# Optimization experiments

Hardware: AMD Instinct MI355X
Metric: run time of the kernel (lower is better)

The kernel has to match this reference:

```python
"""Two-layer interleaved hybrid decoder trunk with adaLN conditioning.

Layer i uses token mixer (i mod 2): 0 = stick-breaking attention, 1 = Griffin RG-LRU recurrent block.
Each layer runs: half-step SwiGLU FFN -> token mixer -> half-step SwiGLU FFN (macaron). Each sub-layer is
pre-RMSNorm'd and modulated by a per-sequence conditioning vector c through adaLN shift / scale / gate.
The trunk ends with one RMSNorm.

Inputs:  x (BATCH, SEQ, D_MODEL) float32, c (BATCH, D_MODEL) float32, plus learned parameters.
Output:  (BATCH, SEQ, D_MODEL).
"""
import jax, jax.numpy as jnp
from jax import lax

D_MODEL = 1024
BATCH = 8
SEQ = 2048
DEPTH = 2

N_MIXERS = 2
SB_HEADS = 16
SB_HEAD_DIM = D_MODEL // SB_HEADS
Q_BLOCK = 128
D_RNN = (D_MODEL * 5) // 4
LRU_BLOCKS = 10
LRU_BLOCK_W = D_RNN // LRU_BLOCKS
CONV_W = 4
LRU_C = 8.0
D_FF = ((8 * D_MODEL // 3 + 127) // 128) * 128
N_SUB = 3
MACARON_W = 0.5
EPS = 1e-6
N_SB_LAYERS = (DEPTH + 1) // 2
N_LRU_LAYERS = DEPTH // 2


def rmsnorm(x, g):
    xf = x.astype(jnp.float32)
    inv = lax.rsqrt(jnp.mean(xf * xf, axis=-1, keepdims=True) + EPS)
    return (xf * inv).astype(x.dtype) * g


def sublayer_input(x, g, mod_j):
    shift, scale, gate = mod_j[:, 0], mod_j[:, 1], mod_j[:, 2]
    h = rmsnorm(x, g) * (1 + scale[:, None, :]) + shift[:, None, :]
    return h, (1 + gate)[:, None, :]


def swiglu(h, w_gu, w_down):
    g, u = jnp.split(h @ w_gu, 2, axis=-1)
    return (jax.nn.silu(g) * u) @ w_down


def stick_breaking_attention(h, w_qkv, w_o):
    B, S, _ = h.shape
    qkv = (h @ w_qkv).reshape(B, S, 3, SB_HEADS, SB_HEAD_DIM)
    qkv = jnp.transpose(qkv, (2, 0, 3, 1, 4)).astype(jnp.float32)
    q = qkv[0] * (SB_HEAD_DIM ** -0.5)
    k, v = qkv[1], qkv[2]
    outs = []
    for blk in range(S // Q_BLOCK):
        t0 = blk * Q_BLOCK
        L = t0 + Q_BLOCK
        z = jnp.einsum('bhqd,bhkd->bhqk', q[:, :, t0:L], k[:, :, :L])
        t_idx = t0 + jnp.arange(Q_BLOCK)
        s_idx = jnp.arange(L)
        mask = s_idx[None, :] < t_idx[:, None]
        log_keep = jnp.where(mask, jax.nn.log_sigmoid(-z), 0.0)
        later = lax.cumsum(log_keep, axis=3, reverse=True) - log_keep
        w = jnp.where(mask, jnp.exp(jax.nn.log_sigmoid(z) + later), 0.0)
        outs.append(jnp.einsum('bhqk,bhkd->bhqd', w, v[:, :, :L]))
    o = jnp.concatenate(outs, axis=2)
    o = jnp.transpose(o, (0, 2, 1, 3)).reshape(B, S, D_MODEL).astype(h.dtype)
    return o @ w_o


def _lin_rec_combine(left, right):
    a1, b1 = left
    a2, b2 = right
    return a1 * a2, a2 * b1 + b2


def rglru_block(h, w_in, conv_w, conv_b, w_r, b_r, w_i, b_i, lam, w_out):
    B, S, _ = h.shape
    gate, xb = jnp.split(h @ w_in, 2, axis=-1)
    xp = jnp.pad(xb, ((0, 0), (CONV_W - 1, 0), (0, 0)))
    xc = conv_b + xp[:, 0:S] * conv_w[0]
    for tap in range(1, CONV_W):
        xc = xc + xp[:, tap:tap + S] * conv_w[tap]
    xblk = xc.reshape(B, S, LRU_BLOCKS, LRU_BLOCK_W)
    r = jax.nn.sigmoid(jnp.einsum('bsnk,nkj->bsnj', xblk, w_r).reshape(B, S, D_RNN) + b_r)
    i = jax.nn.sigmoid(jnp.einsum('bsnk,nkj->bsnj', xblk, w_i).reshape(B, S, D_RNN) + b_i)
    log_a = -LRU_C * r.astype(jnp.float32) * jax.nn.softplus(-lam.astype(jnp.float32))
    a = jnp.exp(log_a)
    b = jnp.sqrt(-jnp.expm1(2.0 * log_a)) * (i * xc).astype(jnp.float32)
    _, hs = lax.associative_scan(_lin_rec_combine, (a, b), axis=1)
    y = jax.nn.gelu(gate) * hs.astype(h.dtype)
    return y @ w_out


def setup_inputs(seed: int = 0) -> dict:
    key = jax.random.key(seed)
    ks = jax.random.split(key, 24)
    D = D_MODEL
    f32 = jnp.float32
    nrm = lambda k, shape, s: jax.random.normal(k, shape, f32) * s
    x = nrm(ks[0], (BATCH, SEQ, D), 1.0)
    c = nrm(ks[1], (BATCH, D), 1.0)
    mod_w = nrm(ks[2], (DEPTH, D, N_SUB * 3 * D), 0.2 * D ** -0.5)
    mod_b = nrm(ks[3], (DEPTH, N_SUB * 3 * D), 0.05)
    norm_g = 1.0 + nrm(ks[4], (DEPTH, N_SUB, D), 0.02)
    ffn_w_gu = nrm(ks[5], (DEPTH, 2, D, 2 * D_FF), D ** -0.5)
    ffn_w_down = nrm(ks[6], (DEPTH, 2, D_FF, D), D_FF ** -0.5)
    sb_w_qkv = nrm(ks[7], (N_SB_LAYERS, D, 3 * D), D ** -0.5)
    sb_w_o = nrm(ks[8], (N_SB_LAYERS, D, D), D ** -0.5)
    lru_w_in = nrm(ks[9], (N_LRU_LAYERS, D, 2 * D_RNN), D ** -0.5)
    lru_conv_w = nrm(ks[10], (N_LRU_LAYERS, CONV_W, D_RNN), CONV_W ** -0.5)
    lru_conv_b = nrm(ks[11], (N_LRU_LAYERS, D_RNN), 0.02)
    lru_w_r = nrm(ks[12], (N_LRU_LAYERS, LRU_BLOCKS, LRU_BLOCK_W, LRU_BLOCK_W), LRU_BLOCK_W ** -0.5)
    lru_b_r = nrm(ks[13], (N_LRU_LAYERS, D_RNN), 0.1)
    lru_w_i = nrm(ks[14], (N_LRU_LAYERS, LRU_BLOCKS, LRU_BLOCK_W, LRU_BLOCK_W), LRU_BLOCK_W ** -0.5)
    lru_b_i = nrm(ks[15], (N_LRU_LAYERS, D_RNN), 0.1)
    a_c = jax.random.uniform(ks[16], (N_LRU_LAYERS, D_RNN), f32, 0.9, 0.999)
    a0 = a_c ** (1.0 / LRU_C)
    lru_lambda = jnp.log(a0) - jnp.log1p(-a0)
    lru_w_out = nrm(ks[17], (N_LRU_LAYERS, D_RNN, D), D_RNN ** -0.5)
    final_norm_g = 1.0 + nrm(ks[18], (D,), 0.02)
    return {"x": x, "c": c, "mod_w": mod_w, "mod_b": mod_b, "norm_g": norm_g,
            "ffn_w_gu": ffn_w_gu, "ffn_w_down": ffn_w_down,
            "sb_w_qkv": sb_w_qkv, "sb_w_o": sb_w_o,
            "lru_w_in": lru_w_in, "lru_conv_w": lru_conv_w, "lru_conv_b": lru_conv_b,
            "lru_w_r": lru_w_r, "lru_b_r": lru_b_r, "lru_w_i": lru_w_i, "lru_b_i": lru_b_i,
            "lru_lambda": lru_lambda, "lru_w_out": lru_w_out, "final_norm_g": final_norm_g}


def reference(x, c, mod_w, mod_b, norm_g, ffn_w_gu, ffn_w_down, sb_w_qkv, sb_w_o,
              lru_w_in, lru_conv_w, lru_conv_b, lru_w_r, lru_b_r, lru_w_i, lru_b_i,
              lru_lambda, lru_w_out, final_norm_g):
    B = x.shape[0]
    c_act = jax.nn.silu(c)
    for layer in range(DEPTH):
        mod = (c_act @ mod_w[layer] + mod_b[layer]).reshape(B, N_SUB, 3, D_MODEL)
        h, g = sublayer_input(x, norm_g[layer, 0], mod[:, 0])
        x = x + MACARON_W * g * swiglu(h, ffn_w_gu[layer, 0], ffn_w_down[layer, 0])
        h, g = sublayer_input(x, norm_g[layer, 1], mod[:, 1])
        j = layer // N_MIXERS
        if layer % N_MIXERS == 0:
            y = stick_breaking_attention(h, sb_w_qkv[j], sb_w_o[j])
        else:
            y = rglru_block(h, lru_w_in[j], lru_conv_w[j], lru_conv_b[j], lru_w_r[j], lru_b_r[j],
                            lru_w_i[j], lru_b_i[j], lru_lambda[j], lru_w_out[j])
        x = x + g * y
        h, g = sublayer_input(x, norm_g[layer, 2], mod[:, 2])
        x = x + MACARON_W * g * swiglu(h, ffn_w_gu[layer, 1], ffn_w_down[layer, 1])
    return rmsnorm(x, final_norm_g)
```

## Files before the change

kernel.hip:

```cpp
#include <hip/hip_runtime.h>
#include <hip/hip_bf16.h>
#include <cstdio>
#include <cstdint>
#include <cmath>

#ifndef PROBE_DUP
#define PROBE_DUP 0
#endif
#ifndef MK_ONE_LAUNCH
#define MK_ONE_LAUNCH 1
#endif

constexpr int BATCH = 8, SEQ = 2048, D = 1024, M = BATCH * SEQ, FF = 2816, NGU = 2 * FF, NQKV = 3 * D, DR = 1280, NIN = 2 * DR, NMOD = 9 * D, NH = 16, HD = 64;
constexpr float RMS_EPS = 1e-6f;
constexpr float LOG2E = 1.4426950408889634f;

__device__ __forceinline__ int opaque_tid() { int t = threadIdx.x; asm volatile("" : "+v"(t)); return t; }


namespace pg8 {
#define PG8_LAS __attribute__((address_space(3)))
typedef unsigned short bf16_t;
typedef short bf16x8 __attribute__((ext_vector_type(8)));
typedef float f32x4 __attribute__((ext_vector_type(4)));
// ... 276 lines not shown

__device__ __forceinline__ void sb_weights(f32x16& p0, f32x16& p1, float& carry, int hi, int qk, bool diag) {
    f32x16 k0v, k1v;
#pragma unroll
    for (int r = 0; r < 16; ++r) {
        const float e0 = __builtin_amdgcn_exp2f(__builtin_fminf(p0[r], 64.f)), e1 = __builtin_amdgcn_exp2f(__builtin_fminf(p1[r], 64.f));
        float kp0 = __builtin_amdgcn_rcpf(1.0f + e0), kp1 = __builtin_amdgcn_rcpf(1.0f + e1);
        float sg0 = e0 * kp0, sg1 = e1 * kp1;
        if (diag) { const int kk = crow(r, hi); if (kk >= qk) { kp0 = 1.f; sg0 = 0.f; } if (kk + 32 >= qk) { kp1 = 1.f; sg1 = 0.f; } }
        k0v[r] = kp0; k1v[r] = kp1; p0[r] = sg0; p1[r] = sg1;
    }
    float R = carry;
#define SBA_GROUP(P, KV, g) do { \
        const float q2 = KV[4 * (g) + 3], q1 = q2 * KV[4 * (g) + 2], q0 = q1 * KV[4 * (g) + 1], gp = q0 * KV[4 * (g)]; \
        const unsigned own = __float_as_uint(gp); auto rr = __builtin_amdgcn_permlane32_swap(own, own, false, false); \
        const float other = __uint_as_float(rr[0] ^ rr[1] ^ own), pairp = __uint_as_float(rr[0]) * __uint_as_float(rr[1]); \
        const float rin = hi ? R : R * other; \
        P[4 * (g) + 3] *= rin; P[4 * (g) + 2] *= rin * q2; P[4 * (g) + 1] *= rin * q1; P[4 * (g)] *= rin * q0; \
        R *= pairp; } while (0)
    SBA_GROUP(p1, k1v, 3); SBA_GROUP(p1, k1v, 2); SBA_GROUP(p1, k1v, 1); SBA_GROUP(p1, k1v, 0);
    SBA_GROUP(p0, k0v, 3); SBA_GROUP(p0, k0v, 2); SBA_GROUP(p0, k0v, 1); SBA_GROUP(p0, k0v, 0);
#undef SBA_GROUP
    carry = R;
}

__device__ __forceinline__ void attn_unit(int b, int h, int qb, const bf16* Q, const bf16* K, const bf16* V, bf16* O, __attribute__((address_space(3))) char* shm) {
    const int tid = opaque_tid(), lane = tid & 63, r32 = lane & 31, hi = lane >> 5; const int wid = __builtin_amdgcn_readfirstlane(tid >> 6);
    const long rowbase = (long)b * SEQ; const int q0 = qb * QB;
    const bf16* Qw = Q + (rowbase + q0 + wid * QBLK) * DM + h * HD;
    const bf16* Kh = K + rowbase * DM + h * HD, * Vh = V + rowbase * DM + h * HD;
    const unsigned lds0 = (unsigned)(uintptr_t)shm;
    const bf16* ksrc = Kh + (long)lane * DM + wid * 8;
    const bf16* vsrc = Vh + (long)(16 * (wid & 3) + (lane >> 2)) * DM + (wid >> 2) * 32 + (lane & 3) * 8;
    const unsigned kdst = lds0 + LDS_K + wid * 1024, vdst = lds0 + LDS_V + wid * 1024;
#define SBA_DMA_K(t, slot) glds16(ksrc + (long)(t) * KVBLK * DM, (unsigned)__builtin_amdgcn_readfirstlane(kdst + (slot)))
#define SBA_DMA_V(t, slot) glds16(vsrc + (long)(t) * KVBLK * DM, (unsigned)__builtin_amdgcn_readfirstlane(vdst + (slot)))
    const int vb0 = (int)(lds0 + LDS_V) + ((lane >> 4) & 1) * 32 + (lane & 3) * 8 + (4 * hi + ((lane & 15) >> 2)) * 64;
    const lds_cptr shm3 = (lds_cptr)shm;
    const int NT = (q0 + QB) / KVBLK;
    SBA_DMA_K(NT - 1, 0); SBA_DMA_V(NT - 1, 0);
    bf16x8 qr[4];
#pragma unroll
    for (int d0 = 0; d0 < 4; ++d0) qr[d0] = *reinterpret_cast<const bf16x8*>(&Qw[(long)r32 * DM + d0 * 16 + hi * 8]);
    f32x16 o[2]; o[0] = f32x16{}; o[1] = f32x16{};
    float carry = 1.0f;
    const int qw0 = q0 + wid * QBLK;
    int slot = 0;
    for (int t = NT - 1; t >= 0; --t) {
        SBA_WAIT_BAR();
        if (t > 0) { SBA_DMA_K(t - 1, slot ^ SLOTB); SBA_DMA_V(t - 1, slot ^ SLOTB); }
        if (64 * t <= qw0) {
            f32x16 p0, p1;
            qkt(p0, p1, shm3 + LDS_K + slot, qr, r32, hi);
            sb_weights(p0, p1, carry, hi, qw0 + r32 - 64 * t, 64 * t + 64 > qw0);
            u32x4 pw0, pw1, pw2, pw3;
            pw0 = (u32x4){cvtpk_s(p0[0], p0[1]), cvtpk_s(p0[2], p0[3]), cvtpk_s(p0[4], p0[5]), cvtpk_s(p0[6], p0[7])};
            pw1 = (u32x4){cvtpk_s(p0[8], p0[9]), cvtpk_s(p0[10], p0[11]), cvtpk_s(p0[12], p0[13]), cvtpk_s(p0[14], p0[15])};
            pw2 = (u32x4){cvtpk_s(p1[0], p1[1]), cvtpk_s(p1[2], p1[3]), cvtpk_s(p1[4], p1[5]), cvtpk_s(p1[6], p1[7])};
            pw3 = (u32x4){cvtpk_s(p1[8], p1[9]), cvtpk_s(p1[10], p1[11]), cvtpk_s(p1[12], p1[13]), cvtpk_s(p1[14], p1[15])};
            __builtin_amdgcn_sched_barrier(0);
            pv(o, vb0 + slot, __builtin_bit_cast(bf16x8, pw0), __builtin_bit_cast(bf16x8, pw1), __builtin_bit_cast(bf16x8, pw2), __builtin_bit_cast(bf16x8, pw3));
        }
        slot ^= SLOTB;
    }
    bf16* Ow = O + (rowbase + q0 + wid * QBLK) * DM + h * HD;
    { __attribute__((address_space(3))) bf16* stg = (__attribute__((address_space(3))) bf16*)(shm3 + LDS_OST) + wid * 2048;
#pragma unroll
      for (int r = 0; r < 16; ++r) { const int orow = crow(r, hi);
#pragma unroll
        for (int d0 = 0; d0 < 2; ++d0) { const unsigned pk = cvtpk_s(o[d0][r], 0.f); stg[orow * 64 + d0 * 32 + r32] = (bf16)(pk & 0xffffu); } }
      asm volatile("s_waitcnt lgkmcnt(0)" ::: "memory");
#pragma unroll
      for (int i = 0; i < 4; ++i) { const int row = i * 8 + (lane >> 3), ch = lane & 7; const u32x4 v = *(const __attribute__((address_space(3))) u32x4*)(stg + row * 64 + ch * 8); *(u32x4*)(Ow + (long)row * DM + ch * 8) = v; } }
    asm volatile("s_waitcnt lgkmcnt(0)\n\ts_barrier" ::: "memory");
#undef SBA_DMA_K
#undef SBA_DMA_V
}
#undef SBA_WAIT_BAR
}

#define GAS __attribute__((address_space(1)))
#define LAS __attribute__((address_space(3)))
typedef unsigned short bf16;
typedef unsigned v4u __attribute__((ext_vector_type(4)));
typedef unsigned v2u __attribute__((ext_vector_type(2)));
typedef float f32x4 __attribute__((ext_vector_type(4)));
typedef short bf16x8 __attribute__((ext_vector_type(8)));
typedef GAS unsigned gu32;
#define RLX_AGENT __ATOMIC_RELAXED, __HIP_MEMORY_SCOPE_AGENT
#define LDS_WAIT() asm volatile("s_waitcnt lgkmcnt(0)" ::: "memory")
#define VM_WAIT() asm volatile("s_waitcnt vmcnt(0)" ::: "memory")
constexpr int NWAVES = 8;

constexpr size_t MiB = 1u << 20;
constexpr size_t WS_CTL = 0, CTL_ZERO_BYTES = 1 * MiB;
constexpr size_t WS_MOD = 1 * MiB;
constexpr size_t WS_SA = 2 * MiB, WS_SB = 3 * MiB;
constexpr size_t WS_WGU = 4 * MiB;
constexpr size_t WS_WDN = 48 * MiB;
constexpr size_t WS_WQKV = 70 * MiB, WS_WO = 76 * MiB, WS_WIN = 78 * MiB, WS_WOUT = 83 * MiB, WS_WRI = 86 * MiB;
constexpr size_t WS_XN = 88 * MiB;
constexpr size_t WS_OV = 120 * MiB;
constexpr size_t WS_ACT = WS_OV, WS_QO = WS_OV, WS_K = WS_OV + 32 * MiB, WS_V = WS_OV + 64 * MiB, WS_GG = WS_OV, WS_XB = WS_OV + 40 * MiB;
constexpr size_t WS_END = 240 * MiB;
constexpr size_t WS_SCR = 256 * MiB, WS_SCR_END = 320 * MiB;
static_assert(WS_WGU + 4 * (size_t)NGU * D * 2 <= WS_WDN && WS_WDN + 4 * (size_t)D * FF * 2 <= WS_WQKV && WS_WQKV + (size_t)NQKV * D * 2 <= WS_WO && WS_WO + (size_t)D * D * 2 <= WS_WIN &&
              WS_WIN + (size_t)NIN * D * 2 <= WS_WOUT && WS_WOUT + (size_t)D * DR * 2 <= WS_WRI && WS_WRI + 10 * 256 * 128 * 2 <= WS_XN && WS_XN + (size_t)M * D * 2 <= WS_OV &&
              WS_ACT + (size_t)M * FF * 2 <= WS_END && WS_V + (size_t)M * D * 2 <= WS_END && WS_XB + (size_t)M * DR * 4 <= WS_END && WS_GG + (size_t)M * DR * 2 <= WS_XB, "d_ws map");
constexpr int CW_BAR = 4096;

constexpr int RING_OFF = 0, RING_BYTES = 131072;
constexpr int LDS_BYTES = 155648;
constexpr int MISC_OFF = LDS_BYTES - 256;

__device__ __forceinline__ unsigned f2bf(float f) { unsigned u = __builtin_bit_cast(unsigned, f); return (u + 0x7fffu + ((u >> 16) & 1u)) >> 16; }
__device__ __forceinline__ unsigned pk2(float lo, float hi) { return f2bf(lo) | (f2bf(hi) << 16); }
__device__ __forceinline__ float bf2f(unsigned short b) { return __builtin_bit_cast(float, (unsigned)b << 16); }

#define XB_TMO      128
#define XB_XCNT(j)  (256  + 64 * (j))
#define XB_XSUB(j)  (1280 + 64 * (j))
#define XB_XGEN(j)  (2304 + 64 * (j))
#define XB_TOP      3328
#define XB_TOPGEN   3392
#define XCD_BAR_WORDS 3456
#define XB_SPIN_CAP (1u << 18)
__device__ __forceinline__ unsigned xb_ld(unsigned* p)              { return __hip_atomic_load(p, __ATOMIC_RELAXED, __HIP_MEMORY_SCOPE_AGENT); }
__device__ __forceinline__ unsigned xb_add(unsigned* p, unsigned v) { return __hip_atomic_fetch_add(p, v, __ATOMIC_RELAXED, __HIP_MEMORY_SCOPE_AGENT); }
__device__ __forceinline__ unsigned xb_xcc_id() { return (unsigned)__builtin_amdgcn_s_getreg((3 << 11) | 20) & 0xFu; }
#define XB_SPIN(cond, bar) do { unsigned _sp = 0; while (cond) { __builtin_amdgcn_s_sleep(1); \
    if ((++_sp & 255u) == 0u) { if (xb_ld(&(bar)[XB_TMO])) break; if (_sp > XB_SPIN_CAP) { atomicAdd(&(bar)[XB_TMO], 1u); break; } } } } while (0)
struct XcdBarrier { unsigned* bar; unsigned x; volatile LAS unsigned* st; };
__device__ __forceinline__ XcdBarrier xcd_barrier_post(unsigned* bar, volatile LAS unsigned* st) {
    XcdBarrier b; b.bar = bar; b.x = xb_xcc_id(); b.st = st;
    if (threadIdx.x == 0) (void)xb_add(&bar[XB_XCNT(b.x)], 1u);
    return b;
}
__device__ __forceinline__ void xcd_barrier_complete(unsigned* bar, unsigned x, unsigned& nloc, unsigned& nx) {
    const unsigned G = gridDim.x * gridDim.y * gridDim.z;
    unsigned sum, cnt, mine, sp = 0u;
    for (;;) {
        sum = 0u; cnt = 0u; mine = 0u;
#pragma unroll
        for (unsigned j = 0; j < 16; ++j) { const unsigned c = xb_ld(&bar[XB_XCNT(j)]); sum += c; cnt += (c > 0u) ? 1u : 0u; mine = (j == x) ? c : mine; }
        if (sum == G) break;
        __builtin_amdgcn_s_sleep(1);
        if ((++sp & 255u) == 0u) { if (xb_ld(&bar[XB_TMO])) break; if (sp > XB_SPIN_CAP) { atomicAdd(&bar[XB_TMO], 1u); break; } }
    }
    nloc = mine > 0u ? mine : 1u; nx = cnt > 0u ? cnt : 1u;
}
__device__ __forceinline__ void xcd_barrier(const XcdBarrier& b) {
    asm volatile("s_waitcnt vmcnt(0)" ::: "memory");
    __syncthreads();
    if (threadIdx.x == 0) {
        GAS unsigned* barg = (GAS unsigned*)b.bar; asm volatile("" : "+s"(barg)); unsigned* bar = (unsigned*)barg;
        __builtin_amdgcn_s_waitcnt(0);
        unsigned nloc = b.st[0], nx = b.st[1];
        if (nloc == 0u) { xcd_barrier_complete(bar, b.x, nloc, nx); b.st[0] = nloc; b.st[1] = nx; }
        const unsigned old = xb_add(&bar[XB_XSUB(b.x)], 1u);
        const unsigned gen = old / nloc;
        if (old + 1u == (gen + 1u) * nloc) {
            __builtin_amdgcn_fence(__ATOMIC_RELEASE, "agent");
            asm volatile("s_waitcnt vmcnt(0)" ::: "memory");
            const unsigned og = xb_add(&bar[XB_TOP], 1u);
            const unsigned tg = og / nx;
            if (og + 1u == (tg + 1u) * nx) xb_add(&bar[XB_TOPGEN], 1u);
            else XB_SPIN(xb_ld(&bar[XB_TOPGEN]) == tg, bar);
            __builtin_amdgcn_fence(__ATOMIC_ACQUIRE, "agent");
            xb_add(&bar[XB_XGEN(b.x)], 1u);
            asm volatile("s_waitcnt vmcnt(0)" ::: "memory");
        } else {
            XB_SPIN(xb_ld(&bar[XB_XGEN(b.x)]) == gen, bar);
            __builtin_amdgcn_fence(__ATOMIC_ACQUIRE, "agent");
            asm volatile("s_waitcnt vmcnt(0)" ::: "memory");
        }
    }
    __syncthreads();
}

struct Args { const float* in[19]; float* out; unsigned char* ws; int ph_lo, ph_hi, use_bar, dup; };

__device__ __forceinline__ float wave_sum(float v) {
#pragma unroll
    for (int o = 1; o < 64; o <<= 1) v += __shfl_xor(v, o);
    return v;
}

__device__ __forceinline__ void tr_tile(const float* src, int lds_, bf16* dst, int ldd, LAS float* scr, int lane) {
#pragma unroll 8
    for (int i = 0; i < 32; ++i) { const int kk = 2 * i + (lane >> 5); scr[kk * 33 + (lane & 31)] = src[(size_t)kk * lds_ + (lane & 31)]; }
    LDS_WAIT(); asm volatile("" ::: "memory");
    const int c = lane & 7;
#pragma unroll
    for (int j = 0; j < 4; ++j) { const int n = (lane >> 3) + 8 * j; const LAS float* s = scr + (8 * c) * 33 + n;
        v4u o; o.x = pk2(s[0 * 33], s[1 * 33]); o.y = pk2(s[2 * 33], s[3 * 33]); o.z = pk2(s[4 * 33], s[5 * 33]); o.w = pk2(s[6 * 33], s[7 * 33]);
        *(GAS v4u*)(dst + (size_t)n * ldd + 8 * c) = o; }
    LDS_WAIT(); asm volatile("" ::: "memory");
}
__device__ __forceinline__ void tr_plain(const float* W, int K, int N, bf16* WT, LAS float* scr, int item, int lane) {
    const int nblk = N / 32, kb = item / nblk, nb = item % nblk, k0 = 64 * kb, n0 = 32 * nb;
    tr_tile(W + (size_t)k0 * N + n0, N, WT + (size_t)n0 * K + k0, K, scr, lane);
}
__device__ __forceinline__ void p0_prologue(const Args& a, unsigned char* ws, LAS unsigned char* lds, int vcu, int G, int tid, int lane, int wave) {
    LAS float* scr = (LAS float*)(lds + wave * 8448);
    const int gw = vcu * NWAVES + wave, NGW = G * NWAVES;
    constexpr int I_GU = (D / 64) * (NGU / 32), I_DN = (FF / 64) * (D / 32), I_QKV = (D / 64) * (NQKV / 32), I_O = (D / 64) * (D / 32), I_IN = (D / 64) * (NIN / 32), I_OUT = (DR / 64) * (D / 32), I_G = 2 * 4;
    constexpr int NITEMS = 4 * I_GU + 4 * I_DN + I_QKV + I_O + I_IN + I_OUT + 20 * I_G;
    for (int it = gw; it < NITEMS; it += NGW) {
        int r = it;
        if (r < 4 * I_GU) {
            const int mat = r / I_GU, item = r % I_GU; const int nblk = NGU / 32, kb = item / nblk, nb = item % nblk, k0 = 64 * kb, n0 = 32 * nb;
            const int isu = n0 >= FF ? 1 : 0, ff0 = n0 - isu * FF, L0 = (ff0 >> 7) * 256 + isu * 128 + (ff0 & 127);
            const float* W = a.in[5] + (size_t)mat * D * NGU; bf16* WT = (bf16*)(ws + WS_WGU) + (size_t)mat * NGU * D;
            tr_tile(W + (size_t)k0 * NGU + n0, NGU, WT + (size_t)L0 * D + k0, D, scr, lane); continue; }
        r -= 4 * I_GU;
        if (r < 4 * I_DN) { const int mat = r / I_DN; tr_plain(a.in[6] + (size_t)mat * FF * D, FF, D, (bf16*)(ws + WS_WDN) + (size_t)mat * D * FF, scr, r % I_DN, lane); continue; }
        r -= 4 * I_DN;
        if (r < I_QKV) { tr_plain(a.in[7], D, NQKV, (bf16*)(ws + WS_WQKV), scr, r, lane); continue; } r -= I_QKV;
        if (r < I_O) { tr_plain(a.in[8], D, D, (bf16*)(ws + WS_WO), scr, r, lane); continue; } r -= I_O;
        if (r < I_IN) { tr_plain(a.in[9], D, NIN, (bf16*)(ws + WS_WIN), scr, r, lane); continue; } r -= I_IN;
        if (r < I_OUT) { tr_plain(a.in[17], DR, D, (bf16*)(ws + WS_WOUT), scr, r, lane); continue; } r -= I_OUT;
        { const int mat = r / I_G, item = r % I_G, n = mat >> 1, isi = mat & 1;
          tr_plain((isi ? a.in[14] : a.in[12]) + (size_t)n * 128 * 128, 128, 128, (bf16*)(ws + WS_WRI) + (size_t)n * 256 * 128 + (size_t)isi * 128 * 128, scr, item, lane); }
    }
    __syncthreads();
    LAS float* ca = (LAS float*)lds;
    LAS float* part = (LAS float*)(lds + 32768);
    for (int i = tid; i < BATCH * D; i += NWAVES * 64) { const int b = i / D, k = i % D; const float c = a.in[1][i]; ca[k * 8 + b] = c * __builtin_amdgcn_rcpf(1.0f + __builtin_amdgcn_exp2f(-c * LOG2E)); }
    __syncthreads();
    float* MOD = (float*)(ws + WS_MOD);
    for (int ch = vcu; ch < 2 * NMOD / 72; ch += G) {
        const int g0 = ch * 72, l = g0 / NMOD, j0 = g0 % NMOD;
        const float* W = a.in[2] + (size_t)l * D * NMOD + j0;
        const int rs = lane / 18, cg = lane % 18;
        f32x4 acc[8];
#pragma unroll
        for (int b = 0; b < 8; ++b) acc[b] = (f32x4){0.f, 0.f, 0.f, 0.f};
        if (rs < 3) {
#pragma unroll 4
            for (int i = 0; i < 43; ++i) { const int kl = 3 * i + rs; if (kl < 128) { const int k = wave * 128 + kl;
                const f32x4 w = *(const f32x4*)(W + (size_t)k * NMOD + 4 * cg);
                const f32x4 c0 = *(const LAS f32x4*)(ca + k * 8), c1 = *(const LAS f32x4*)(ca + k * 8 + 4);
                acc[0] += w * c0[0]; acc[1] += w * c0[1]; acc[2] += w * c0[2]; acc[3] += w * c0[3]; acc[4] += w * c1[0]; acc[5] += w * c1[1]; acc[6] += w * c1[2]; acc[7] += w * c1[3]; } }
#pragma unroll
            for (int b = 0; b < 8; ++b) *(LAS f32x4*)(part + ((wave * 3 + rs) * 8 + b) * 72 + 4 * cg) = acc[b];
        }
        __syncthreads();
        for (int o = tid; o < 8 * 72; o += NWAVES * 64) { const int b = o / 72, j = o % 72; float s = a.in[3][(size_t)l * NMOD + j0 + j];
#pragma unroll
            for (int p = 0; p < 24; ++p) s += part[(p * 8 + b) * 72 + j];
            MOD[((size_t)l * BATCH + b) * NMOD + j0 + j] = s; }
        __syncthreads();
    }
}

__device__ __forceinline__ void norm_mod_phase(const float* x, const float* g, const float* shift, const float* scale, bf16* XN, int vcu, int G, int lane, int wave) {
    const int gw = vcu * NWAVES + wave, NGW = G * NWAVES;
    for (int blk = gw; blk < M / 8; blk += NGW) {
        const int row0 = blk * 8, b = row0 / SEQ;
        f32x4 gs[4], sh[4];
#pragma unroll
        for (int j = 0; j < 4; ++j) { const int c = 4 * lane + 256 * j; gs[j] = *(const f32x4*)(g + c) * (*(const f32x4*)(scale + (size_t)b * NMOD + c) + 1.0f); sh[j] = *(const f32x4*)(shift + (size_t)b * NMOD + c); }
#pragma unroll 2
        for (int r = 0; r < 8; ++r) {
            const f32x4* xr = (const f32x4*)(x + (size_t)(row0 + r) * D) + lane;
            f32x4 v[4]; float s = 0.f;
#pragma unroll
            for (int j = 0; j < 4; ++j) { v[j] = xr[64 * j]; s += (v[j].x * v[j].x + v[j].y * v[j].y) + (v[j].z * v[j].z + v[j].w * v[j].w); }
            const float inv = 1.0f / sqrtf(wave_sum(s) * (1.f / D) + RMS_EPS);
            v2u* o8 = (v2u*)(XN + (size_t)(row0 + r) * D) + lane;
#pragma unroll
            for (int j = 0; j < 4; ++j) { const f32x4 h = v[j] * inv * gs[j] + sh[j]; v2u w; w.x = pk2(h.x, h.y); w.y = pk2(h.z, h.w); o8[64 * j] = w; }
        }
    }
}
__device__ __forceinline__ void final_norm_phase(const float* x, const float* g, float* out, int vcu, int G, int lane, int wave) {
    const int gw = vcu * NWAVES + wave, NGW = G * NWAVES;
    f32x4 gs[4];
#pragma unroll
    for (int j = 0; j < 4; ++j) gs[j] = *(const f32x4*)(g + 4 * lane + 256 * j);
    for (int row = gw; row < M; row += NGW) {
        const f32x4* xr = (const f32x4*)(x + (size_t)row * D) + lane;
        f32x4 v[4]; float s = 0.f;
#pragma unroll
        for (int j = 0; j < 4; ++j) { v[j] = xr[64 * j]; s += (v[j].x * v[j].x + v[j].y * v[j].y) + (v[j].z * v[j].z + v[j].w * v[j].w); }
        const float inv = 1.0f / sqrtf(wave_sum(s) * (1.f / D) + RMS_EPS);
        f32x4* o = (f32x4*)(out + (size_t)row * D) + lane;
#pragma unroll
        for (int j = 0; j < 4; ++j) o[64 * j] = v[j] * inv * gs[j];
    }
}

namespace lru {
constexpr int WSTR = 272;
constexpr int OFF_W = 0;
constexpr int OFF_XT = OFF_W + 256 * WSTR;
constexpr int OFF_AT = OFF_XT + 35 * 512;
constexpr int OFF_XC = OFF_AT + 32 * WSTR;
constexpr int OFF_A = OFF_XC + 32 * 512;
constexpr int OFF_B = OFF_A + 32 * 512;
constexpr int OFF_P = OFF_B + 32 * 512;
constexpr int LDS_END = OFF_P + 8 * 512;
static_assert(LDS_END <= MISC_OFF, "lru LDS map");
__device__ __forceinline__ float sigmoidf_(float x) { return __builtin_amdgcn_rcpf(1.0f + __builtin_amdgcn_exp2f(-x * LOG2E)); }

template <int PASS> __device__ __forceinline__ void lru_unit(const Args& a, unsigned char* ws, bf16* Yout, LAS unsigned char* lds, int chunk, int n, int tid, int lane, int wave) {
    const bf16* Wg = (const bf16*)(ws + WS_WRI) + (size_t)n * 256 * 128;
    float* XB = (float*)(ws + WS_XB); bf16* GG = (bf16*)(ws + WS_GG); float* SA = (float*)(ws + WS_SA); float* SB = (float*)(ws + WS_SB);
    LAS float* XT = (LAS float*)(lds + OFF_XT); LAS float* XC = (LAS float*)(lds + OFF_XC); LAS float* Aa = (LAS float*)(lds + OFF_A); LAS float* Bb = (LAS float*)(lds + OFF_B); LAS float* P = (LAS float*)(lds + OFF_P);
    for (int i = tid; i < 256 * 16; i += NWAVES * 64) { const int row = i >> 4, c16 = i & 15; *(LAS v4u*)(lds + OFF_W + row * WSTR + c16 * 16) = *(const v4u*)(Wg + row * 128 + c16 * 8); }
    if (tid < 128) { const int ch = n * 128 + tid;
        P[0 * 128 + tid] = a.in[10][0 * DR + ch]; P[1 * 128 + tid] = a.in[10][1 * DR + ch]; P[2 * 128 + tid] = a.in[10][2 * DR + ch]; P[3 * 128 + tid] = a.in[10][3 * DR + ch];
        P[4 * 128 + tid] = a.in[11][ch]; P[5 * 128 + tid] = a.in[13][ch]; P[6 * 128 + tid] = a.in[15][ch]; P[7 * 128 + tid] = 8.0f * log1pf(expf(-a.in[16][ch])); }
    float h = 0.f, Ac = 1.f;
    if (PASS == 2 && tid < 128) { const int cs = chunk & 15, c0 = chunk - cs;
        for (int c = 0; c < cs; ++c) { const size_t idx = (size_t)(c0 + c) * DR + n * 128 + tid; h = SA[idx] * h + SB[idx]; } }
    const int seq0 = (chunk >> 4) * SEQ;
    for (int sub = 0; sub < 4; ++sub) {
        const int r0 = chunk * 128 + sub * 32;
        for (int i = tid; i < 35 * 32; i += NWAVES * 64) { const int j = i >> 5, c4 = i & 31, grow = r0 - 3 + j;
            f32x4 v = (f32x4){0.f, 0.f, 0.f, 0.f}; if (grow >= seq0) v = *(const f32x4*)(XB + (size_t)grow * DR + n * 128 + 4 * c4);
            *(LAS f32x4*)(XT + j * 128 + 4 * c4) = v; }
        __syncthreads();
        { const int row = tid >> 4, c8 = (tid & 15) * 8; float xc[8];
#pragma unroll
          for (int e = 0; e < 8; ++e) { const int ch = c8 + e; float s = P[4 * 128 + ch];
#pragma unroll
              for (int tap = 0; tap < 4; ++tap) s += XT[(row + tap) * 128 + ch] * P[tap * 128 + ch];
              xc[e] = s; XC[row * 128 + ch] = s; }
          v4u o; o.x = pk2(xc[0], xc[1]); o.y = pk2(xc[2], xc[3]); o.z = pk2(xc[4], xc[5]); o.w = pk2(xc[6], xc[7]);
          *(LAS v4u*)(lds + OFF_AT + row * WSTR + c8 * 2) = o; }
        __syncthreads();
        { const int rg = wave & 1, cq = wave >> 1, fr = lane & 15, fq = lane >> 4;
          f32x4 acc[4];
#pragma unroll
          for (int t = 0; t < 4; ++t) acc[t] = (f32x4){0.f, 0.f, 0.f, 0.f};
#pragma unroll
          for (int ks = 0; ks < 4; ++ks) { const bf16x8 af = *(const LAS bf16x8*)(lds + OFF_AT + (16 * rg + fr) * WSTR + (32 * ks + 8 * fq) * 2);
#pragma unroll
              for (int t = 0; t < 4; ++t) { const int orow = (t >> 1) * 128 + 32 * cq + 16 * (t & 1) + fr; const bf16x8 bfg = *(const LAS bf16x8*)(lds + OFF_W + orow * WSTR + (32 * ks + 8 * fq) * 2);
                  acc[t] = __builtin_amdgcn_mfma_f32_16x16x32_bf16(bfg, af, acc[t], 0, 0, 0); } }
          const int row = 16 * rg + fr;
#pragma unroll
          for (int tt = 0; tt < 2; ++tt)
#pragma unroll
              for (int e = 0; e < 4; ++e) { const int ch = 32 * cq + 16 * tt + 4 * fq + e;
                  const float r = sigmoidf_(acc[tt][e] + P[5 * 128 + ch]), ig = sigmoidf_(acc[2 + tt][e] + P[6 * 128 + ch]);
                  const float la = -r * P[7 * 128 + ch], av = expf(la), bv = sqrtf(-expm1f(2.0f * la)) * (ig * XC[row * 128 + ch]);
                  Aa[row * 128 + ch] = av; Bb[row * 128 + ch] = bv; } }
        __syncthreads();
        if (tid < 128) {
#pragma unroll 8
            for (int r = 0; r < 32; ++r) { const float av = Aa[r * 128 + tid], bv = Bb[r * 128 + tid]; h = av * h + bv; Ac *= av; if (PASS == 2) Bb[r * 128 + tid] = h; } }
        if (PASS == 2) {
            __syncthreads();
            const int row = tid >> 4, c8 = (tid & 15) * 8; bf16* gp = GG + (size_t)(r0 + row) * DR + n * 128 + c8;
            const v4u gv = *(const v4u*)gp; const LAS float* hp = Bb + row * 128 + c8;
            v4u o;
            o.x = pk2(bf2f((unsigned short)(gv.x & 0xffffu)) * hp[0], bf2f((unsigned short)(gv.x >> 16)) * hp[1]); o.y = pk2(bf2f((unsigned short)(gv.y & 0xffffu)) * hp[2], bf2f((unsigned short)(gv.y >> 16)) * hp[3]);
            o.z = pk2(bf2f((unsigned short)(gv.z & 0xffffu)) * hp[4], bf2f((unsigned short)(gv.z >> 16)) * hp[5]); o.w = pk2(bf2f((unsigned short)(gv.w & 0xffffu)) * hp[6], bf2f((unsigned short)(gv.w >> 16)) * hp[7]);
            *(v4u*)(Yout + (size_t)(r0 + row) * DR + n * 128 + c8) = o;
        }
    }
    if (PASS == 1 && tid < 128) { const size_t idx = (size_t)chunk * DR + n * 128 + tid; SA[idx] = Ac; SB[idx] = h; }
    __syncthreads();
}
}

enum { PH_PROLOGUE = 0, PH_NORM, PH_GU, PH_DOWN, PH_QKV, PH_ATTN, PH_WO, PH_WIN, PH_LRU1, PH_LRU2, PH_WOUT, PH_FINAL };
constexpr int NPHASES = 23;
__constant__ unsigned char PH_KIND[NPHASES] = { PH_PROLOGUE,
    PH_NORM, PH_GU, PH_DOWN,  PH_NORM, PH_QKV, PH_ATTN, PH_WO,            PH_NORM, PH_GU, PH_DOWN,
    PH_NORM, PH_GU, PH_DOWN,  PH_NORM, PH_WIN, PH_LRU1, PH_LRU2, PH_WOUT, PH_NORM, PH_GU, PH_DOWN,
    PH_FINAL };
__constant__ unsigned char PH_LAYER[NPHASES] = { 0, 0,0,0, 0,0,0,0, 0,0,0, 1,1,1, 1,1,1,1,1, 1,1,1, 1 };
__constant__ unsigned char PH_SUB[NPHASES]   = { 0, 0,0,0, 1,1,1,1, 2,2,2, 0,0,0, 1,1,1,1,1, 2,2,2, 0 };

__global__ void __launch_bounds__(NWAVES * 64, 2) fwd_kernel(Args args) {
    extern __shared__ __attribute__((aligned(16))) unsigned char lds_raw[];
    LAS unsigned char* lds = (LAS unsigned char*)lds_raw;
    volatile LAS unsigned* MISC = (volatile LAS unsigned*)(lds + MISC_OFF);
    const int tid0 = threadIdx.x;
    const int G = gridDim.x; const int bx = blockIdx.x; const int vcu = (G % 8 == 0) ? (bx % 8) * (G / 8) + bx / 8 : bx;
    unsigned char* ws0 = args.ws;
    gu32* ctl = (gu32*)(ws0 + WS_CTL);
    for (int u = tid0; u < 64; u += NWAVES * 64) MISC[u] = 0u;
    __syncthreads();
    XcdBarrier bar; bar.bar = (unsigned*)(ctl + CW_BAR); bar.x = 0; bar.st = nullptr;
    if (args.use_bar) bar = xcd_barrier_post((unsigned*)(ctl + CW_BAR), MISC + 8);

    float* X = args.out;

    for (int ph = args.ph_lo; ph < args.ph_hi; ++ph) {
        const int kind = PH_KIND[ph], l = PH_LAYER[ph], sub = PH_SUB[ph];
        const int reps = ((args.dup >> kind) & 1) ? 2 : 1;
        for (int rep = 0; rep < reps; ++rep) {
        int tid = tid0; asm volatile("" : "+v"(tid)); GAS unsigned char* wsg = (GAS unsigned char*)ws0; asm volatile("" : "+s"(wsg)); unsigned char* ws = (unsigned char*)wsg;
        const int lane = tid & 63, wave = __builtin_amdgcn_readfirstlane(tid >> 6);
        float* MOD = (float*)(ws + WS_MOD); bf16* XN = (bf16*)(ws + WS_XN);
        const float* modl = MOD + (size_t)l * BATCH * NMOD + (size_t)sub * 3 * D;
        const int fidx = l * 2 + (sub == 2 ? 1 : 0);
        const bool dry = rep + 1 < reps;
        if (kind == PH_PROLOGUE) {
            p0_prologue(args, ws, lds, vcu, G, tid, lane, wave);
        } else if (kind == PH_NORM) {
            const float* xin = (ph == 1) ? args.in[0] : X;
            norm_mod_phase(xin, args.in[4] + (size_t)(l * 3 + sub) * D, modl, modl + D, XN, vcu, G, lane, wave);
        } else if (kind == PH_GU) {
            pg8::Gemm g{XN, (const bf16*)(ws + WS_WGU) + (size_t)fidx * NGU * D, M, NGU, D}; pg8::StaticOrder S; S.init(M, NGU, G, bx);
            pg8::EpiSwiglu E{(bf16*)(ws + WS_ACT), FF};
            pg8::gemm_phase<pg8::EpiSwiglu, pg8::StaticOrder, true, true>(lds + RING_OFF, g, S, E);
        } else if (kind == PH_DOWN || kind == PH_WO || kind == PH_WOUT) {
            const bf16* A; const bf16* Bt; int K; float mw;
            if (kind == PH_DOWN) { A = (const bf16*)(ws + WS_ACT); Bt = (const bf16*)(ws + WS_WDN) + (size_t)fidx * D * FF; K = FF; mw = 0.5f; }
            else if (kind == PH_WO) { A = (const bf16*)(ws + WS_QO); Bt = (const bf16*)(ws + WS_WO); K = D; mw = 1.0f; }
            else { A = (const bf16*)(ws + WS_GG); Bt = (const bf16*)(ws + WS_WOUT); K = DR; mw = 1.0f; }
            const float* base = (ph == 3) ? args.in[0] : X;
            pg8::Gemm g{A, Bt, M, D, K}; pg8::StaticOrder S; S.init(M, D, G, bx);
            pg8::EpiResid E{base, dry ? (float*)(ws + WS_SCR) : X, D, modl + 2 * D, NMOD, mw};
            pg8::gemm_phase<pg8::EpiResid, pg8::StaticOrder, true, true>(lds + RING_OFF, g, S, E);
        } else if (kind == PH_QKV) {
            pg8::Gemm g{XN, (const bf16*)(ws + WS_WQKV), M, NQKV, D}; pg8::StaticOrder S; S.init(M, NQKV, G, bx);
            pg8::EpiQKV E{(bf16*)(ws + WS_QO), D, D, (size_t)(WS_K - WS_QO) / 2, 0.125f * LOG2E};
            pg8::gemm_phase<pg8::EpiQKV, pg8::StaticOrder, true, true>(lds + RING_OFF, g, S, E);
        } else if (kind == PH_ATTN) {
            const sba::bf16* Qp = (const sba::bf16*)(ws + WS_QO); const sba::bf16* Kp = (const sba::bf16*)(ws + WS_K); const sba::bf16* Vp = (const sba::bf16*)(ws + WS_V);
            sba::bf16* Op = (sba::bf16*)(ws + (dry ? WS_SCR : WS_QO));
            if (G == 256) {
                const int bh = vcu >> 1, hf = vcu & 1;
                for (int i = 0; i < 4; ++i) { const int qb = (i == 0) ? 7 - hf : (i == 1) ? hf : (i == 2) ? 5 - hf : 2 + hf;
                    sba::attn_unit(bh / NH, bh % NH, qb, Qp, Kp, Vp, Op, (LAS char*)(lds + RING_OFF)); }
            } else {
                for (int it = vcu; it < BATCH * NH * 8; it += G) sba::attn_unit((it >> 3) / NH, (it >> 3) % NH, it & 7, Qp, Kp, Vp, Op, (LAS char*)(lds + RING_OFF));
            }
        } else if (kind == PH_WIN) {
            pg8::Gemm g{XN, (const bf16*)(ws + WS_WIN), M, NIN, D}; pg8::StaticOrder S; S.init(M, NIN, G, bx);
            pg8::EpiLruIn E{(bf16*)(ws + WS_GG), (float*)(ws + WS_XB), DR};
            pg8::gemm_phase<pg8::EpiLruIn, pg8::StaticOrder, true, true>(lds + RING_OFF, g, S, E);
        } else if (kind == PH_LRU1) {
            for (int u = vcu; u < 1280; u += G) lru::lru_unit<1>(args, ws, nullptr, lds, u & 127, u >> 7, tid, lane, wave);
        } else if (kind == PH_LRU2) {
            for (int u = vcu; u < 1280; u += G) lru::lru_unit<2>(args, ws, (bf16*)(ws + (dry ? WS_SCR : WS_GG)), lds, u & 127, u >> 7, tid, lane, wave);
        } else {
            final_norm_phase(X, args.in[18], dry ? (float*)(ws + WS_SCR) : X, vcu, G, lane, wave);
        }
        if (dry) xcd_barrier(bar);
        }
        if (ph + 1 < args.ph_hi) xcd_barrier(bar);
    }
}

extern "C" void kernel_launch(void* const* d_in, const int* in_sizes, int n_in, void* d_out, int out_size, void* d_ws, size_t ws_size, hipStream_t stream) {
    static int grid = 0;
    if (grid == 0) {
        if (n_in != 19 || in_sizes[0] != M * D || out_size != M * D || ws_size < WS_SCR_END) { fprintf(stderr, "kernel_launch: unexpected shapes (n_in %d, in0 %d, out %d, ws %zu); nothing launched\n", n_in, n_in > 0 ? in_sizes[0] : -1, out_size, ws_size); grid = -1; return; }
        int dev = 0, cus = 0, per_cu = 0;
        if (hipGetDevice(&dev) != hipSuccess || hipDeviceGetAttribute(&cus, hipDeviceAttributeMultiprocessorCount, dev) != hipSuccess) { fprintf(stderr, "kernel_launch: device query failed\n"); grid = -1; return; }
        if (hipFuncSetAttribute((const void*)fwd_kernel, hipFuncAttributeMaxDynamicSharedMemorySize, LDS_BYTES) != hipSuccess) { fprintf(stderr, "kernel_launch: hipFuncSetAttribute failed\n"); grid = -1; return; }
        if (hipOccupancyMaxActiveBlocksPerMultiprocessor(&per_cu, (const void*)fwd_kernel, NWAVES * 64, LDS_BYTES) != hipSuccess || per_cu < 1)
            fprintf(stderr, "kernel_launch: note: occupancy query reports %d workgroups per CU\n", per_cu);
        (void)hipGetLastError();
        grid = cus;
    }
    if (grid < 0) return;
    if (hipMemsetAsync((char*)d_ws + WS_CTL, 0, CTL_ZERO_BYTES, stream) != hipSuccess) { fprintf(stderr, "kernel_launch: hipMemsetAsync failed\n"); return; }
    Args a{};
    for (int i = 0; i < 19; ++i) a.in[i] = (const float*)d_in[i];
    a.out = (float*)d_out; a.ws = (unsigned char*)d_ws; a.dup = PROBE_DUP;
#if MK_ONE_LAUNCH
    a.ph_lo = 0; a.ph_hi = NPHASES; a.use_bar = 1;
    hipLaunchKernelGGL(fwd_kernel, dim3(grid), dim3(NWAVES * 64), LDS_BYTES, stream, a);
#else
    for (int ph = 0; ph < NPHASES; ++ph) { a.ph_lo = ph; a.ph_hi = ph + 1; a.use_bar = 0;
        hipLaunchKernelGGL(fwd_kernel, dim3(grid), dim3(NWAVES * 64), LDS_BYTES, stream, a); }
#endif
    const hipError_t le = hipPeekAtLastError();
    if (le != hipSuccess) fprintf(stderr, "kernel_launch: launch failed: %s\n", hipGetErrorName(le));
}
```

Before: 2.113 ms.

## Pipeline RG-LRU chunk loads, reuse gate weights across contiguous units, cheapen gate math

Each workgroup now gets a contiguous range of LRU units, so the gate weight tile and per-channel parameters are loaded into LDS only when the block index changes. The conv input rows and gate values for the next 32-row sub-block are prefetched into registers while the current one is computed, which drops one barrier per sub-block. Gate math folds LOG2E into the biases, vectorises the LDS reads and writes, and replaces expf/expm1f with exp2 plus a polynomial for small arguments. The trade-offs are more register pressure and small accuracy differences from the approximate expm1.

```diff
diff --git a/kernel.hip b/kernel.hip
--- a/kernel.hip
+++ b/kernel.hip
@@ -602,68 +602,91 @@
 constexpr int OFF_P = OFF_B + 32 * 512;
 constexpr int LDS_END = OFF_P + 8 * 512;
 static_assert(LDS_END <= MISC_OFF, "lru LDS map");
-__device__ __forceinline__ float sigmoidf_(float x) { return __builtin_amdgcn_rcpf(1.0f + __builtin_amdgcn_exp2f(-x * LOG2E)); }
-
-template <int PASS> __device__ __forceinline__ void lru_unit(const Args& a, unsigned char* ws, bf16* Yout, LAS unsigned char* lds, int chunk, int n, int tid, int lane, int wave) {
-    const bf16* Wg = (const bf16*)(ws + WS_WRI) + (size_t)n * 256 * 128;
-    float* XB = (float*)(ws + WS_XB); bf16* GG = (bf16*)(ws + WS_GG); float* SA = (float*)(ws + WS_SA); float* SB = (float*)(ws + WS_SB);
+
+template <int PASS> __device__ __forceinline__ void lru_pass(const Args& a, unsigned char* ws, bf16* Yout, LAS unsigned char* lds, int id0, int id1, int tid, int lane, int wave) {
+    float* XB = (float*)(ws + WS_XB); const bf16* GG = (const bf16*)(ws + WS_GG); float* SA = (float*)(ws + WS_SA); float* SB = (float*)(ws + WS_SB);
     LAS float* XT = (LAS float*)(lds + OFF_XT); LAS float* XC = (LAS float*)(lds + OFF_XC); LAS float* Aa = (LAS float*)(lds + OFF_A); LAS float* Bb = (LAS float*)(lds + OFF_B); LAS float* P = (LAS float*)(lds + OFF_P);
-    for (int i = tid; i < 256 * 16; i += NWAVES * 64) { const int row = i >> 4, c16 = i & 15; *(LAS v4u*)(lds + OFF_W + row * WSTR + c16 * 16) = *(const v4u*)(Wg + row * 128 + c16 * 8); }
-    if (tid < 128) { const int ch = n * 128 + tid;
-        P[0 * 128 + tid] = a.in[10][0 * DR + ch]; P[1 * 128 + tid] = a.in[10][1 * DR + ch]; P[2 * 128 + tid] = a.in[10][2 * DR + ch]; P[3 * 128 + tid] = a.in[10][3 * DR + ch];
-        P[4 * 128 + tid] = a.in[11][ch]; P[5 * 128 + tid] = a.in[13][ch]; P[6 * 128 + tid] = a.in[15][ch]; P[7 * 128 + tid] = 8.0f * log1pf(expf(-a.in[16][ch])); }
-    float h = 0.f, Ac = 1.f;
-    if (PASS == 2 && tid < 128) { const int cs = chunk & 15, c0 = chunk - cs;
-        for (int c = 0; c < cs; ++c) { const size_t idx = (size_t)(c0 + c) * DR + n * 128 + tid; h = SA[idx] * h + SB[idx]; } }
-    const int seq0 = (chunk >> 4) * SEQ;
-    for (int sub = 0; sub < 4; ++sub) {
-        const int r0 = chunk * 128 + sub * 32;
-        for (int i = tid; i < 35 * 32; i += NWAVES * 64) { const int j = i >> 5, c4 = i & 31, grow = r0 - 3 + j;
-            f32x4 v = (f32x4){0.f, 0.f, 0.f, 0.f}; if (grow >= seq0) v = *(const f32x4*)(XB + (size_t)grow * DR + n * 128 + 4 * c4);
-            *(LAS f32x4*)(XT + j * 128 + 4 * c4) = v; }
+    int ncur = -1;
+    for (int id = id0; id < id1; ++id) {
+        const int n = id >> 7, chunk = id & 127;
+        const int seq0 = (chunk >> 4) * SEQ;
+        const float* xcol = XB + n * 128;
+#define LRU_LOADX(dst, r0_) do { _Pragma("unroll") for (int q = 0; q < 3; ++q) { const int i = tid + 512 * q; dst[q] = (f32x4){0.f, 0.f, 0.f, 0.f}; \
+            if (i < 35 * 32) { const int grow = (r0_) - 3 + (i >> 5); if (grow >= seq0) dst[q] = *(const f32x4*)(xcol + (size_t)grow * DR + 4 * (i & 31)); } } } while (0)
+#define LRU_STOREX(src) do { _Pragma("unroll") for (int q = 0; q < 3; ++q) { const int i = tid + 512 * q; if (i < 35 * 32) *(LAS f32x4*)(XT + (i >> 5) * 128 + 4 * (i & 31)) = src[q]; } } while (0)
+        f32x4 xr[3]; v4u gcur = (v4u){0u, 0u, 0u, 0u}, gnext = (v4u){0u, 0u, 0u, 0u};
+        const int yrow = tid >> 4, yc8 = (tid & 15) * 8;
+        LRU_LOADX(xr, chunk * 128);
+        if (PASS == 2) gcur = *(const v4u*)(GG + (size_t)(chunk * 128 + yrow) * DR + n * 128 + yc8);
+        if (n != ncur) {
+            const bf16* Wg = (const bf16*)(ws + WS_WRI) + (size_t)n * 256 * 128;
+            for (int i = tid; i < 256 * 16; i += NWAVES * 64) { const int row = i >> 4, c16 = i & 15; *(LAS v4u*)(lds + OFF_W + row * WSTR + c16 * 16) = *(const v4u*)(Wg + row * 128 + c16 * 8); }
+            if (tid < 128) { const int ch = n * 128 + tid;
+                P[0 * 128 + tid] = a.in[10][0 * DR + ch]; P[1 * 128 + tid] = a.in[10][1 * DR + ch]; P[2 * 128 + tid] = a.in[10][2 * DR + ch]; P[3 * 128 + tid] = a.in[10][3 * DR + ch];
+                P[4 * 128 + tid] = a.in[11][ch]; P[5 * 128 + tid] = a.in[13][ch] * LOG2E; P[6 * 128 + tid] = a.in[15][ch] * LOG2E; P[7 * 128 + tid] = 8.0f * log1pf(expf(-a.in[16][ch])); }
+            ncur = n;
+        }
+        float h = 0.f, Ac = 1.f;
+        if (PASS == 2 && tid < 128) { const int cs = chunk & 15, c0 = chunk - cs;
+            for (int c = 0; c < cs; ++c) { const size_t idx = (size_t)(c0 + c) * DR + n * 128 + tid; h = SA[idx] * h + SB[idx]; } }
+        LRU_STOREX(xr);
+        LRU_LOADX(xr, chunk * 128 + 32);
         __syncthreads();
-        { const int row = tid >> 4, c8 = (tid & 15) * 8; float xc[8];
-#pragma unroll
-          for (int e = 0; e < 8; ++e) { const int ch = c8 + e; float s = P[4 * 128 + ch];
-#pragma unroll
-              for (int tap = 0; tap < 4; ++tap) s += XT[(row + tap) * 128 + ch] * P[tap * 128 + ch];
-              xc[e] = s; XC[row * 128 + ch] = s; }
-          v4u o; o.x = pk2(xc[0], xc[1]); o.y = pk2(xc[2], xc[3]); o.z = pk2(xc[4], xc[5]); o.w = pk2(xc[6], xc[7]);
-          *(LAS v4u*)(lds + OFF_AT + row * WSTR + c8 * 2) = o; }
+#pragma unroll 1
+        for (int sub = 0; sub < 4; ++sub) {
+            const int r0 = chunk * 128 + sub * 32;
+            if (PASS == 2 && sub < 3) gnext = *(const v4u*)(GG + (size_t)(r0 + 32 + yrow) * DR + n * 128 + yc8);
+            { const int row = tid >> 4, c8 = (tid & 15) * 8; float xc[8];
+#pragma unroll
+              for (int e = 0; e < 8; ++e) { const int ch = c8 + e; float s = P[4 * 128 + ch];
+#pragma unroll
+                  for (int tap = 0; tap < 4; ++tap) s += XT[(row + tap) * 128 + ch] * P[tap * 128 + ch];
+                  xc[e] = s; }
+              *(LAS f32x4*)(XC + row * 128 + c8) = (f32x4){xc[0], xc[1], xc[2], xc[3]}; *(LAS f32x4*)(XC + row * 128 + c8 + 4) = (f32x4){xc[4], xc[5], xc[6], xc[7]};
+              v4u o; o.x = pk2(xc[0], xc[1]); o.y = pk2(xc[2], xc[3]); o.z = pk2(xc[4], xc[5]); o.w = pk2(xc[6], xc[7]);
+              *(LAS v4u*)(lds + OFF_AT + row * WSTR + c8 * 2) = o; }
+            __syncthreads();
+            if (sub < 3) { LRU_STOREX(xr); if (sub < 2) LRU_LOADX(xr, r0 + 64); }
+            { const int rg = wave & 1, cq = wave >> 1, fr = lane & 15, fq = lane >> 4;
+              f32x4 acc[4];
+#pragma unroll
+              for (int t = 0; t < 4; ++t) acc[t] = (f32x4){0.f, 0.f, 0.f, 0.f};
+#pragma unroll
+              for (int ks = 0; ks < 4; ++ks) { const bf16x8 af = *(const LAS bf16x8*)(lds + OFF_AT + (16 * rg + fr) * WSTR + (32 * ks + 8 * fq) * 2);
+#pragma unroll
+                  for (int t = 0; t < 4; ++t) { const int orow = (t >> 1) * 128 + 32 * cq + 16 * (t & 1) + fr; const bf16x8 bfg = *(const LAS bf16x8*)(lds + OFF_W + orow * WSTR + (32 * ks + 8 * fq) * 2);
+                      acc[t] = __builtin_amdgcn_mfma_f32_16x16x32_bf16(bfg, af, acc[t], 0, 0, 0); } }
+              const int row = 16 * rg + fr;
+#pragma unroll
+              for (int tt = 0; tt < 2; ++tt) { const int ch0 = 32 * cq + 16 * tt + 4 * fq;
+                  const f32x4 br = *(const LAS f32x4*)(P + 5 * 128 + ch0), bi = *(const LAS f32x4*)(P + 6 * 128 + ch0), sp = *(const LAS f32x4*)(P + 7 * 128 + ch0), xcv = *(const LAS f32x4*)(XC + row * 128 + ch0);
+                  f32x4 av, bv;
+#pragma unroll
+                  for (int e = 0; e < 4; ++e) {
+                      const float r = __builtin_amdgcn_rcpf(1.0f + __builtin_amdgcn_exp2f(-(acc[tt][e] * LOG2E + br[e]))), ig = __builtin_amdgcn_rcpf(1.0f + __builtin_amdgcn_exp2f(-(acc[2 + tt][e] * LOG2E + bi[e])));
+                      const float la = -r * sp[e], aa = __builtin_amdgcn_exp2f(la * LOG2E), t = 2.0f * la;
+                      const float em_small = -t * (1.0f + t * (0.5f + t * (0.16666667f + t * (0.041666668f + t * 0.0083333338f)))), em = (t > -0.25f) ? em_small : (1.0f - aa * aa);
+                      av[e] = aa; bv[e] = __builtin_amdgcn_sqrtf(em) * (ig * xcv[e]); }
+                  *(LAS f32x4*)(Aa + row * 128 + ch0) = av; *(LAS f32x4*)(Bb + row * 128 + ch0) = bv; } }
+            __syncthreads();
+            if (tid < 128) {
+#pragma unroll 8
+                for (int r = 0; r < 32; ++r) { const float av = Aa[r * 128 + tid], bv = Bb[r * 128 + tid]; h = av * h + bv; Ac *= av; if (PASS == 2) Bb[r * 128 + tid] = h; } }
+            if (PASS == 2) {
+                __syncthreads();
+                const LAS float* hp = Bb + yrow * 128 + yc8; const f32x4 h0 = *(const LAS f32x4*)hp, h1 = *(const LAS f32x4*)(hp + 4);
+                v4u o;
+                o.x = pk2(bf2f((unsigned short)(gcur.x & 0xffffu)) * h0[0], bf2f((unsigned short)(gcur.x >> 16)) * h0[1]); o.y = pk2(bf2f((unsigned short)(gcur.y & 0xffffu)) * h0[2], bf2f((unsigned short)(gcur.y >> 16)) * h0[3]);
+                o.z = pk2(bf2f((unsigned short)(gcur.z & 0xffffu)) * h1[0], bf2f((unsigned short)(gcur.z >> 16)) * h1[1]); o.w = pk2(bf2f((unsigned short)(gcur.w & 0xffffu)) * h1[2], bf2f((unsigned short)(gcur.w >> 16)) * h1[3]);
+                *(v4u*)(Yout + (size_t)(r0 + yrow) * DR + n * 128 + yc8) = o;
+                gcur = gnext;
+            }
+        }
+        if (PASS == 1 && tid < 128) { const size_t idx = (size_t)chunk * DR + n * 128 + tid; SA[idx] = Ac; SB[idx] = h; }
         __syncthreads();
-        { const int rg = wave & 1, cq = wave >> 1, fr = lane & 15, fq = lane >> 4;
-          f32x4 acc[4];
-#pragma unroll
-          for (int t = 0; t < 4; ++t) acc[t] = (f32x4){0.f, 0.f, 0.f, 0.f};
-#pragma unroll
-          for (int ks = 0; ks < 4; ++ks) { const bf16x8 af = *(const LAS bf16x8*)(lds + OFF_AT + (16 * rg + fr) * WSTR + (32 * ks + 8 * fq) * 2);
-#pragma unroll
-              for (int t = 0; t < 4; ++t) { const int orow = (t >> 1) * 128 + 32 * cq + 16 * (t & 1) + fr; const bf16x8 bfg = *(const LAS bf16x8*)(lds + OFF_W + orow * WSTR + (32 * ks + 8 * fq) * 2);
-                  acc[t] = __builtin_amdgcn_mfma_f32_16x16x32_bf16(bfg, af, acc[t], 0, 0, 0); } }
-          const int row = 16 * rg + fr;
-#pragma unroll
-          for (int tt = 0; tt < 2; ++tt)
-#pragma unroll
-              for (int e = 0; e < 4; ++e) { const int ch = 32 * cq + 16 * tt + 4 * fq + e;
-                  const float r = sigmoidf_(acc[tt][e] + P[5 * 128 + ch]), ig = sigmoidf_(acc[2 + tt][e] + P[6 * 128 + ch]);
-                  const float la = -r * P[7 * 128 + ch], av = expf(la), bv = sqrtf(-expm1f(2.0f * la)) * (ig * XC[row * 128 + ch]);
-                  Aa[row * 128 + ch] = av; Bb[row * 128 + ch] = bv; } }
-        __syncthreads();
-        if (tid < 128) {
-#pragma unroll 8
-            for (int r = 0; r < 32; ++r) { const float av = Aa[r * 128 + tid], bv = Bb[r * 128 + tid]; h = av * h + bv; Ac *= av; if (PASS == 2) Bb[r * 128 + tid] = h; } }
-        if (PASS == 2) {
-            __syncthreads();
-            const int row = tid >> 4, c8 = (tid & 15) * 8; bf16* gp = GG + (size_t)(r0 + row) * DR + n * 128 + c8;
-            const v4u gv = *(const v4u*)gp; const LAS float* hp = Bb + row * 128 + c8;
-            v4u o;
-            o.x = pk2(bf2f((unsigned short)(gv.x & 0xffffu)) * hp[0], bf2f((unsigned short)(gv.x >> 16)) * hp[1]); o.y = pk2(bf2f((unsigned short)(gv.y & 0xffffu)) * hp[2], bf2f((unsigned short)(gv.y >> 16)) * hp[3]);
-            o.z = pk2(bf2f((unsigned short)(gv.z & 0xffffu)) * hp[4], bf2f((unsigned short)(gv.z >> 16)) * hp[5]); o.w = pk2(bf2f((unsigned short)(gv.w & 0xffffu)) * hp[6], bf2f((unsigned short)(gv.w >> 16)) * hp[7]);
-            *(v4u*)(Yout + (size_t)(r0 + row) * DR + n * 128 + c8) = o;
-        }
-    }
-    if (PASS == 1 && tid < 128) { const size_t idx = (size_t)chunk * DR + n * 128 + tid; SA[idx] = Ac; SB[idx] = h; }
-    __syncthreads();
+#undef LRU_LOADX
+#undef LRU_STOREX
+    }
 }
 }
 
@@ -738,9 +761,9 @@
             pg8::EpiLruIn E{(bf16*)(ws + WS_GG), (float*)(ws + WS_XB), DR};
             pg8::gemm_phase<pg8::EpiLruIn, pg8::StaticOrder, true, true>(lds + RING_OFF, g, S, E);
         } else if (kind == PH_LRU1) {
-            for (int u = vcu; u < 1280; u += G) lru::lru_unit<1>(args, ws, nullptr, lds, u & 127, u >> 7, tid, lane, wave);
+            { const int upw = (1280 + G - 1) / G, id0 = vcu * upw, id1 = (id0 + upw < 1280) ? id0 + upw : 1280; lru::lru_pass<1>(args, ws, nullptr, lds, id0, id1, tid, lane, wave); }
         } else if (kind == PH_LRU2) {
-            for (int u = vcu; u < 1280; u += G) lru::lru_unit<2>(args, ws, (bf16*)(ws + (dry ? WS_SCR : WS_GG)), lds, u & 127, u >> 7, tid, lane, wave);
+            { const int upw = (1280 + G - 1) / G, id0 = vcu * upw, id1 = (id0 + upw < 1280) ? id0 + upw : 1280; lru::lru_pass<2>(args, ws, (bf16*)(ws + (dry ? WS_SCR : WS_GG)), lds, id0, id1, tid, lane, wave); }
         } else {
             final_norm_phase(X, args.in[18], dry ? (float*)(ws + WS_SCR) : X, vcu, G, lane, wave);
         }
```

Result: faster. 1.965 ms (-7.0%).
